# Optimization experiments

Measured on AMD Instinct MI355X. Metric: run time of the kernel, lower is better.

The kernel has to match this reference:

```python
"""Hybrid streaming-encoder trunk: DEPTH layers of parallel head-group token mixing plus a squared-ReLU MLP.

Each layer (pre-RMSNorm, plain residual adds):
  h = x + W_out( GroupRMSNorm( concat[ A(n), B(n), C(n) ] ) ),   n = RMSNorm(x)
  y = h + W_down( relu(W_up RMSNorm(h))^2 )
where one combined input projection of n is split column-wise into
  A: chunked attention (8 heads x 64) over own chunk + 8 previous chunks of 64 frames,
     learned per-head bias indexed by clipped relative distance
  B: short gated convolution (256 ch): Bg * causal_depthwise_conv3(Cg * xh)
  C: gMLP spatial gating (256 ch, 4 groups): u * (tril(W_s) LN(v) + b) in blocks of 128 positions
A final RMSNorm is applied after the last layer.

Inputs:  x (BATCH, SEQ, D_MODEL) float32 plus per-layer parameters stacked on a leading DEPTH axis.
Output:  (BATCH, SEQ, D_MODEL).
"""
import jax, jax.numpy as jnp
from jax import lax
import numpy as np

D_MODEL = 1024
BATCH = 2
SEQ = 16384
DEPTH = 4

CHUNK = 64
LEFT_CHUNKS = 8
BAND = (LEFT_CHUNKS + 1) * CHUNK
ATT_HEAD_DIM = 64
ATT_HEADS = D_MODEL // 128
ATT_WIDTH = ATT_HEADS * ATT_HEAD_DIM
REL_CLIP = 128
CONV_CH = D_MODEL // 4
CONV_K = 3
SG_WIDTH = D_MODEL // 4
SG_GROUPS = 4
SG_GROUP_DIM = SG_WIDTH // SG_GROUPS
SG_BLOCK = 128
GROUP_DIM = 64
MIX_WIDTH = ATT_WIDTH + CONV_CH + SG_WIDTH
N_GROUPS = MIX_WIDTH // GROUP_DIM
IN_WIDTH = 3 * ATT_WIDTH + 3 * CONV_CH + 2 * SG_WIDTH
D_FF = 4 * D_MODEL
EPS = 1e-6


def rms_norm(x, g):
    xf = x.astype(jnp.float32)
    y = xf * lax.rsqrt(jnp.mean(xf * xf, axis=-1, keepdims=True) + EPS)
    return (y * g.astype(jnp.float32)).astype(x.dtype)


def layer_norm(x, g, b):
    xf = x.astype(jnp.float32)
    mu = jnp.mean(xf, axis=-1, keepdims=True)
    var = jnp.mean(jnp.square(xf - mu), axis=-1, keepdims=True)
    y = (xf - mu) * lax.rsqrt(var + EPS)
    return (y * g.astype(jnp.float32) + b.astype(jnp.float32)).astype(x.dtype)


def chunked_rel_attention(q, k, v, rel_bias):
    b, s, h, dh = q.shape
    n_c = s // CHUNK
    qc = q.reshape(b, n_c, CHUNK, h, dh)
    pad = ((0, 0), (LEFT_CHUNKS, 0), (0, 0), (0, 0), (0, 0))
    kp = jnp.pad(k.reshape(b, n_c, CHUNK, h, dh), pad)
    vp = jnp.pad(v.reshape(b, n_c, CHUNK, h, dh), pad)
    kb = jnp.stack([kp[:, j:j + n_c] for j in range(LEFT_CHUNKS + 1)], axis=2).reshape(b, n_c, BAND, h, dh)
    vb = jnp.stack([vp[:, j:j + n_c] for j in range(LEFT_CHUNKS + 1)], axis=2).reshape(b, n_c, BAND, h, dh)
    rel = jnp.arange(CHUNK)[:, None] + LEFT_CHUNKS * CHUNK - jnp.arange(BAND)[None, :]
    idx = jnp.clip(rel, -REL_CLIP, REL_CLIP) + REL_CLIP
    bias = rel_bias.astype(jnp.float32)[:, idx]
    key_chunk = jnp.arange(n_c)[:, None] - LEFT_CHUNKS + jnp.arange(BAND)[None, :] // CHUNK
    valid = key_chunk >= 0
    scores = jnp.einsum('bnqhd,bnkhd->bnhqk', qc, kb).astype(jnp.float32) * (dh ** -0.5)
    scores = scores + bias[None, None]
    scores = jnp.where(valid[None, :, None, None, :], scores, jnp.float32(-1e30))
    p = jax.nn.softmax(scores, axis=-1).astype(v.dtype)
    out = jnp.einsum('bnhqk,bnkhd->bnqhd', p, vb)
    return out.reshape(b, s, h * dh)


def gated_short_conv(bg, cg, xh, conv_w):
    z = cg * xh
    s = z.shape[1]
    zp = jnp.pad(z, ((0, 0), (CONV_K - 1, 0), (0, 0)))
    y = sum(zp[:, j:j + s] * conv_w[j] for j in range(CONV_K))
    return bg * y


def spatial_gating(u, v, ln_g, ln_b, sg_w, sg_b):
    b, s, _ = u.shape
    u = jax.nn.gelu(u, approximate=False)
    v = layer_norm(jax.nn.gelu(v, approximate=False), ln_g, ln_b)
    vb = v.reshape(b, s // SG_BLOCK, SG_BLOCK, SG_GROUPS, SG_GROUP_DIM)
    mask = jnp.tril(jnp.ones((SG_BLOCK, SG_BLOCK), dtype=sg_w.dtype))
    ws = sg_w * mask[None]
    mixed = jnp.einsum('gts,bnsgc->bntgc', ws, vb) + sg_b.T[None, None, :, :, None]
    return u * mixed.reshape(b, s, SG_WIDTH)


def setup_inputs(seed: int = 0) -> dict:
    key = jax.random.key(seed)
    ks = jax.random.split(key, 16)
    f32 = jnp.float32
    nrm = lambda k, shp, sc: jax.random.normal(k, shp, f32) * sc
    return {
        "x": nrm(ks[0], (BATCH, SEQ, D_MODEL), 1.0),
        "mix_norm_g": 1.0 + nrm(ks[1], (DEPTH, D_MODEL), 0.02),
        "w_in": nrm(ks[2], (DEPTH, D_MODEL, IN_WIDTH), D_MODEL ** -0.5),
        "rel_bias": nrm(ks[3], (DEPTH, ATT_HEADS, 2 * REL_CLIP + 1), 0.1),
        "conv_w": nrm(ks[4], (DEPTH, CONV_K, CONV_CH), CONV_K ** -0.5),
        "sg_ln_g": 1.0 + nrm(ks[5], (DEPTH, SG_WIDTH), 0.02),
        "sg_ln_b": nrm(ks[6], (DEPTH, SG_WIDTH), 0.02),
        "sg_w": nrm(ks[7], (DEPTH, SG_GROUPS, SG_BLOCK, SG_BLOCK), 0.5 * SG_BLOCK ** -0.5),
        "sg_b": 1.0 + nrm(ks[8], (DEPTH, SG_GROUPS, SG_BLOCK), 0.02),
        "group_norm_g": 1.0 + nrm(ks[9], (DEPTH, MIX_WIDTH), 0.02),
        "w_out": nrm(ks[10], (DEPTH, MIX_WIDTH, D_MODEL), 0.5 * MIX_WIDTH ** -0.5),
        "mlp_norm_g": 1.0 + nrm(ks[11], (DEPTH, D_MODEL), 0.02),
        "w_up": nrm(ks[12], (DEPTH, D_MODEL, D_FF), D_MODEL ** -0.5),
        "w_down": nrm(ks[13], (DEPTH, D_FF, D_MODEL), 0.5 * D_FF ** -0.5),
        "final_norm_g": 1.0 + nrm(ks[14], (D_MODEL,), 0.02),
    }


def reference(x, mix_norm_g, w_in, rel_bias, conv_w, sg_ln_g, sg_ln_b, sg_w, sg_b,
              group_norm_g, w_out, mlp_norm_g, w_up, w_down, final_norm_g):
    b, s, _ = x.shape
    cuts = np.cumsum([ATT_WIDTH, ATT_WIDTH, ATT_WIDTH, CONV_CH, CONV_CH, CONV_CH, SG_WIDTH])
    for l in range(DEPTH):
        n = rms_norm(x, mix_norm_g[l])
        proj = jnp.einsum('bsd,de->bse', n, w_in[l])
        q, k, v, bg, cg, xh, su, sv = jnp.split(proj, cuts, axis=-1)
        shp = (b, s, ATT_HEADS, ATT_HEAD_DIM)
        y_a = chunked_rel_attention(q.reshape(shp), k.reshape(shp), v.reshape(shp), rel_bias[l])
        y_b = gated_short_conv(bg, cg, xh, conv_w[l])
        y_c = spatial_gating(su, sv, sg_ln_g[l], sg_ln_b[l], sg_w[l], sg_b[l])
        mixed = jnp.concatenate([y_a, y_b, y_c], axis=-1)
        g = group_norm_g[l].reshape(N_GROUPS, GROUP_DIM)
        mixed = rms_norm(mixed.reshape(b, s, N_GROUPS, GROUP_DIM), g).reshape(b, s, MIX_WIDTH)
        x = x + jnp.einsum('bse,ed->bsd', mixed, w_out[l])
        hdn = jnp.einsum('bsd,df->bsf', rms_norm(x, mlp_norm_g[l]), w_up[l])
        hdn = jnp.square(jax.nn.relu(hdn))
        x = x + jnp.einsum('bsf,fd->bsd', hdn, w_down[l])
    return rms_norm(x, final_norm_g)
```

## Files before the change

### kernel.hip

```cpp
#include <hip/hip_runtime.h>
#include <hip/hip_cooperative_groups.h>
#include <cstdio>
#include <cstdint>
namespace cg = cooperative_groups;
namespace pg8 {
#define PG8_LAS __attribute__((address_space(3)))
typedef unsigned short bf16_t;
typedef short bf16x8 __attribute__((ext_vector_type(8)));
typedef float f32x4 __attribute__((ext_vector_type(4)));
typedef unsigned u32x4 __attribute__((ext_vector_type(4)));
constexpr int BM = 256, BK = 64, HALF = 128, HTB = HALF * BK * 2  , STAGE_BYTES = 8 * HTB, NXCD = 8, WGM = 8;

__host__ __device__ __forceinline__ int lds_byte(int r, int c) { const int st = (r >> 4) * 2 + (c >> 5), rr = r & 15, cc = c & 31, ob = rr * 64 + cc * 2; return st * 1024 + (ob ^ (((ob >> 9) & 1) << 5)); }
__host__ __device__ __forceinline__ void stage_rc(int b, int& R, int& C) { const int st = b / 1024, sb = b % 1024, swz = sb ^ (((sb >> 9) & 1) << 5); R = (st >> 1) * 16 + swz / 64; C = (st & 1) * 32 + (swz % 64) / 2; }
__host__ __device__ __forceinline__ int perm32(int rho) { const int n = rho >> 4, i = rho & 15; return 8 * (i >> 2) + 4 * n + (i & 3); }

struct Unit { int pm, pn; };
struct Gemm { const bf16_t* A; const bf16_t* Bt; int M, N, K; };

struct StaticOrder {
    int nM, nN, nwg, G, c;
    __host__ __device__ void init(int M, int N, int G_, int c_) { nM = M / BM; nN = N / BM; nwg = nM * nN; G = G_; c = c_; }
    __host__ __device__ bool next(int i, Unit& u) const {
        const long L = (long)i * G + c; if (L >= nwg) return false;
// ... 267 lines not shown
    asm volatile("" ::: "memory");
    const int iq0 = qh * 32 + fr;
    for (int j = j0; j <= 8; ++j) {
        bf16x8 kn[4][2];
        { const int jn = (j < 8) ? j + 1 : 8; const bf16* kb = kbase + (size_t)(c - 8 + jn) * 64 * PW; att_load_k(kn, kb, fr, fq); att_load_v(vn, kb + (COL_V - COL_K), lane); }
        f32x4 s[4][2];
#pragma unroll
        for (int kt = 0; kt < 4; ++kt)
#pragma unroll
            for (int qt = 0; qt < 2; ++qt) { f32x4 a = (f32x4){0.f, 0.f, 0.f, 0.f}; a = MFMA16(kf[kt][0], qf[qt][0], a); a = MFMA16(kf[kt][1], qf[qt][1], a); s[kt][qt] = a; }
        if (j <= 5) { const float bc = tb[256];
#pragma unroll
            for (int kt = 0; kt < 4; ++kt)
#pragma unroll
                for (int qt = 0; qt < 2; ++qt) s[kt][qt] = s[kt][qt] + bc;
        } else { const int cb = 512 - 64 * j;
#pragma unroll
            for (int kt = 0; kt < 4; ++kt)
#pragma unroll
                for (int qt = 0; qt < 2; ++qt)
#pragma unroll
                    for (int r = 0; r < 4; ++r) { int rel = (iq0 + qt * 16) - (kt * 16 + 4 * fq + r) + cb; rel = rel < -128 ? -128 : (rel > 128 ? 128 : rel); s[kt][qt][r] += tb[rel + 128]; }
        }
        bf16x8 pf[2][2];
#pragma unroll
        for (int qt = 0; qt < 2; ++qt) {
            float mx = s[0][qt][0];
#pragma unroll
            for (int kt = 0; kt < 4; ++kt)
#pragma unroll
                for (int r = 0; r < 4; ++r) mx = fmaxf(mx, s[kt][qt][r]);
            mx = fmaxf(mx, __shfl_xor(mx, 16)); mx = fmaxf(mx, __shfl_xor(mx, 32));
            const float mn = fmaxf(mrun[qt], mx), al = __builtin_amdgcn_exp2f(mrun[qt] - mn); mrun[qt] = mn;
            float ps = 0.f;
#pragma unroll
            for (int kt = 0; kt < 4; ++kt)
#pragma unroll
                for (int r = 0; r < 4; ++r) { const float p = __builtin_amdgcn_exp2f(s[kt][qt][r] - mn); s[kt][qt][r] = p; ps += p; }
            lrun[qt] = lrun[qt] * al + ps;
#pragma unroll
            for (int dt = 0; dt < 4; ++dt) o[dt][qt] = o[dt][qt] * al;
#pragma unroll
            for (int s2 = 0; s2 < 2; ++s2) { u32x4 w; w.x = cvtpk(s[2 * s2][qt][0], s[2 * s2][qt][1]); w.y = cvtpk(s[2 * s2][qt][2], s[2 * s2][qt][3]);
                w.z = cvtpk(s[2 * s2 + 1][qt][0], s[2 * s2 + 1][qt][1]); w.w = cvtpk(s[2 * s2 + 1][qt][2], s[2 * s2 + 1][qt][3]); pf[qt][s2] = __builtin_bit_cast(bf16x8, w); }
        }
        const LAS unsigned char* vrd = Vl + (4 * fq + (fr >> 2)) * VP + (lane & 3) * 8;
#pragma unroll
        for (int s2 = 0; s2 < 2; ++s2)
#pragma unroll
            for (int dt = 0; dt < 4; ++dt) {
                const s16x4 lo = tr_read(vrd + (32 * s2) * VP + dt * 32), hi = tr_read(vrd + (32 * s2 + 16) * VP + dt * 32);
                const bf16x8 vf = cat8(lo, hi);
#pragma unroll
                for (int qt = 0; qt < 2; ++qt) o[dt][qt] = MFMA16(vf, pf[qt][s2], o[dt][qt]);
            }
        asm volatile("" ::: "memory");
        att_store_v(Vl, vn, lane);
        asm volatile("" ::: "memory");
#pragma unroll
        for (int kt = 0; kt < 4; ++kt)
#pragma unroll
            for (int ks = 0; ks < 2; ++ks) kf[kt][ks] = kn[kt][ks];
    }
#pragma unroll
    for (int qt = 0; qt < 2; ++qt) {
        float l = lrun[qt]; l += __shfl_xor(l, 16); l += __shfl_xor(l, 32);
        const float inv = 1.0f / l; float q = 0.f;
#pragma unroll
        for (int dt = 0; dt < 4; ++dt) { o[dt][qt] = o[dt][qt] * inv; const f32x4 v = o[dt][qt]; q += (v[0] * v[0] + v[1] * v[1]) + (v[2] * v[2] + v[3] * v[3]); }
        q += __shfl_xor(q, 16); q += __shfl_xor(q, 32);
        const float rs = __builtin_amdgcn_rsqf(q * (1.0f / 64.0f) + EPS);
        bf16* op = mixed + (tokq + qt * 16 + fr) * DM + h * 64 + 4 * fq;
#pragma unroll
        for (int dt = 0; dt < 4; ++dt) { const f32x4 v = o[dt][qt] * rs; u32x2 w; w.x = cvtpk(v[0], v[1]); w.y = cvtpk(v[2], v[3]); *(u32x2*)(op + dt * 16) = w; }
    }
}

constexpr int ATT_SLOT = 16384, ATT_TB_OFF = 4 * ATT_SLOT;
__device__ __forceinline__ int att_swz(int row) { return (((row >> 1) & 3) << 1) | ((row >> 3) & 1); }
__device__ __forceinline__ void attn_unit2(const bf16* proj, bf16* mixed, const float* relb, int b, int h, int cq, LAS unsigned char* lds, int tid, int wid, int lane) {
    const int fr = lane & 15, fq = lane >> 4, ci = wid >> 1, qh = wid & 1;
    const size_t tokq = (size_t)b * SEQ + (size_t)(cq * 4 + ci) * 64 + qh * 32;
    LAS float* tb = (LAS float*)(lds + ATT_TB_OFF);
    for (int i = tid; i < 257; i += 512) tb[i] = relb[h * 257 + i] * LOG2E;
    bf16x8 qf[2][2];
#pragma unroll
    for (int qt = 0; qt < 2; ++qt)
#pragma unroll
        for (int ks = 0; ks < 2; ++ks) qf[qt][ks] = *(const bf16x8*)(proj + (tokq + qt * 16 + fr) * PW + h * 64 + ks * 32 + fq * 8);
    asm volatile("s_waitcnt vmcnt(0) lgkmcnt(0)" ::: "memory");
    const int srow = 8 * wid + (lane >> 3), sch = (lane & 7) ^ att_swz(srow);
    const bf16* ksrc = proj + ((long)b * SEQ + (long)(4 * cq - 8) * 64 + srow) * PW + COL_K + h * 64 + sch * 8;
    const unsigned ldsw = (unsigned)wid * 1024u;
#define ATT_DMA(t_) do { const int tt_ = (t_) > 11 ? 11 : (t_); const int sl_ = (tt_ & 3) * ATT_SLOT; const bf16* g_ = ksrc + (long)tt_ * 64 * PW; \
        __builtin_amdgcn_global_load_lds((const unsigned*)g_, (LAS unsigned*)(lds + sl_ + ldsw), 16, 0, 0); \
        __builtin_amdgcn_global_load_lds((const unsigned*)(g_ + (COL_V - COL_K)), (LAS unsigned*)(lds + sl_ + 8192 + ldsw), 16, 0, 0); } while (0)
    const int t0 = (cq < 2) ? 8 - 4 * cq : 0;
    ATT_DMA(t0); ATT_DMA(t0 + 1); ATT_DMA(t0 + 2);
    float mrun[2] = {-1e30f, -1e30f}, lrun[2] = {0.f, 0.f};
    f32x4 o[4][2];
#pragma unroll
    for (int dt = 0; dt < 4; ++dt)
#pragma unroll
        for (int qt = 0; qt < 2; ++qt) o[dt][qt] = (f32x4){0.f, 0.f, 0.f, 0.f};
    const int iq0 = qh * 32 + fr;
    const int koff = fr * 128, kswz = att_swz(fr);
    const int vrow = 4 * fq + (fr >> 2), vswz = att_swz(vrow), voff = vrow * 128 + 8 * (fr & 1), vch = (fr & 3) >> 1;
#pragma unroll 1
    for (int t = t0; t < 12; ++t) {
        asm volatile("s_waitcnt vmcnt(4)" ::: "memory");
        __builtin_amdgcn_s_barrier();
        asm volatile("" ::: "memory");
        ATT_DMA(t + 3);
        const int j = t - ci;
        if (j >= 0 && j <= 8) {
            const LAS unsigned char* Ks = lds + (t & 3) * ATT_SLOT; const LAS unsigned char* Vs = Ks + 8192;
            f32x4 s[4][2];
#pragma unroll
            for (int kt = 0; kt < 4; ++kt) {
                const bf16x8 k0 = *(const LAS bf16x8*)(Ks + kt * 2048 + koff + (((0 + fq) ^ kswz) << 4)), k1 = *(const LAS bf16x8*)(Ks + kt * 2048 + koff + (((4 + fq) ^ kswz) << 4));
#pragma unroll
                for (int qt = 0; qt < 2; ++qt) { f32x4 a = (f32x4){0.f, 0.f, 0.f, 0.f}; a = MFMA16(k0, qf[qt][0], a); a = MFMA16(k1, qf[qt][1], a); s[kt][qt] = a; }
            }
            if (j <= 5) { const float bc = tb[256];
#pragma unroll
                for (int kt = 0; kt < 4; ++kt)
#pragma unroll
                    for (int qt = 0; qt < 2; ++qt) s[kt][qt] = s[kt][qt] + bc;
            } else { const int cb = 512 - 64 * j;
#pragma unroll
                for (int kt = 0; kt < 4; ++kt)
#pragma unroll
                    for (int qt = 0; qt < 2; ++qt)
#pragma unroll
                        for (int r = 0; r < 4; ++r) { int rel = (iq0 + qt * 16) - (kt * 16 + 4 * fq + r) + cb; rel = rel < -128 ? -128 : (rel > 128 ? 128 : rel); s[kt][qt][r] += tb[rel + 128]; }
            }
            bf16x8 pf[2][2];
#pragma unroll
            for (int qt = 0; qt < 2; ++qt) {
                float mx = s[0][qt][0];
#pragma unroll
                for (int kt = 0; kt < 4; ++kt)
#pragma unroll
                    for (int r = 0; r < 4; ++r) mx = fmaxf(mx, s[kt][qt][r]);
                mx = fmaxf(mx, __shfl_xor(mx, 16)); mx = fmaxf(mx, __shfl_xor(mx, 32));
                const float mn = fmaxf(mrun[qt], mx), al = __builtin_amdgcn_exp2f(mrun[qt] - mn); mrun[qt] = mn;
                float ps = 0.f;
#pragma unroll
                for (int kt = 0; kt < 4; ++kt)
#pragma unroll
                    for (int r = 0; r < 4; ++r) { const float p = __builtin_amdgcn_exp2f(s[kt][qt][r] - mn); s[kt][qt][r] = p; ps += p; }
                lrun[qt] = lrun[qt] * al + ps;
#pragma unroll
                for (int dt = 0; dt < 4; ++dt) o[dt][qt] = o[dt][qt] * al;
#pragma unroll
                for (int s2 = 0; s2 < 2; ++s2) { u32x4 w; w.x = cvtpk(s[2 * s2][qt][0], s[2 * s2][qt][1]); w.y = cvtpk(s[2 * s2][qt][2], s[2 * s2][qt][3]);
                    w.z = cvtpk(s[2 * s2 + 1][qt][0], s[2 * s2 + 1][qt][1]); w.w = cvtpk(s[2 * s2 + 1][qt][2], s[2 * s2 + 1][qt][3]); pf[qt][s2] = __builtin_bit_cast(bf16x8, w); }
            }
#pragma unroll
            for (int s2 = 0; s2 < 2; ++s2) {
                s16x4 lo[4], hi[4];
#pragma unroll
                for (int dt = 0; dt < 4; ++dt) { const unsigned va = (unsigned)(uintptr_t)(Vs + voff) + (unsigned)(((2 * dt + vch) ^ vswz) << 4);
                    asm volatile("ds_read_b64_tr_b16 %0, %1 offset:%c2" : "=&v"(lo[dt]) : "v"(va), "i"((32 * s2) * 128) : "memory");
                    asm volatile("ds_read_b64_tr_b16 %0, %1 offset:%c2" : "=&v"(hi[dt]) : "v"(va), "i"((32 * s2 + 16) * 128) : "memory"); }
                asm volatile("s_waitcnt lgkmcnt(0)" : "+v"(lo[0]), "+v"(hi[0]), "+v"(lo[1]), "+v"(hi[1]), "+v"(lo[2]), "+v"(hi[2]), "+v"(lo[3]), "+v"(hi[3]) :: "memory");
#pragma unroll
                for (int dt = 0; dt < 4; ++dt) { const bf16x8 vf = cat8(lo[dt], hi[dt]);
#pragma unroll
                    for (int qt = 0; qt < 2; ++qt) o[dt][qt] = MFMA16(vf, pf[qt][s2], o[dt][qt]); }
            }
        }
    }
#undef ATT_DMA
#pragma unroll
    for (int qt = 0; qt < 2; ++qt) {
        float l = lrun[qt]; l += __shfl_xor(l, 16); l += __shfl_xor(l, 32);
        const float inv = 1.0f / l; float q = 0.f;
#pragma unroll
        for (int dt = 0; dt < 4; ++dt) { o[dt][qt] = o[dt][qt] * inv; const f32x4 v = o[dt][qt]; q += (v[0] * v[0] + v[1] * v[1]) + (v[2] * v[2] + v[3] * v[3]); }
        q += __shfl_xor(q, 16); q += __shfl_xor(q, 32);
        const float rs = __builtin_amdgcn_rsqf(q * (1.0f / 64.0f) + EPS);
        bf16* op = mixed + (tokq + qt * 16 + fr) * DM + h * 64 + 4 * fq;
#pragma unroll
        for (int dt = 0; dt < 4; ++dt) { const f32x4 v = o[dt][qt] * rs; u32x2 w; w.x = cvtpk(v[0], v[1]); w.y = cvtpk(v[2], v[3]); *(u32x2*)(op + dt * 16) = w; }
    }
    asm volatile("s_waitcnt vmcnt(0) lgkmcnt(0)" ::: "memory"); __builtin_amdgcn_s_barrier(); asm volatile("" ::: "memory");
}

__device__ __forceinline__ void unpack8(float (&f)[8], u32x4 w) { f[0] = bf_lo(w.x); f[1] = bf_hi(w.x); f[2] = bf_lo(w.y); f[3] = bf_hi(w.y); f[4] = bf_lo(w.z); f[5] = bf_hi(w.z); f[6] = bf_lo(w.w); f[7] = bf_hi(w.w); }
__device__ __forceinline__ void conv_item(const bf16* proj, bf16* mixed, const float* cw, int item, int tid) {
    const int oc = tid & 31, c0 = oc * 8;
    float w0[8], w1[8], w2[8];
#pragma unroll
    for (int i = 0; i < 8; ++i) { w0[i] = cw[c0 + i]; w1[i] = cw[256 + c0 + i]; w2[i] = cw[512 + c0 + i]; }
#pragma unroll 1
    for (int pass = 0; pass < 4; ++pass) {
        const int t = item * 64 + pass * 16 + (tid >> 5), ts = t & (SEQ - 1);
        const bf16* rp = proj + (size_t)t * PW + c0;
        float bg[8], z[8], y[8], a[8], x[8];
        unpack8(bg, *(const u32x4*)(rp + COL_BG));
        unpack8(a, *(const u32x4*)(rp + COL_CG)); unpack8(x, *(const u32x4*)(rp + COL_XH));
#pragma unroll
        for (int i = 0; i < 8; ++i) y[i] = w2[i] * (a[i] * x[i]);
        if (ts >= 1) { unpack8(a, *(const u32x4*)(rp - PW + COL_CG)); unpack8(x, *(const u32x4*)(rp - PW + COL_XH));
#pragma unroll
            for (int i = 0; i < 8; ++i) y[i] += w1[i] * (a[i] * x[i]); }
        if (ts >= 2) { unpack8(a, *(const u32x4*)(rp - 2 * PW + COL_CG)); unpack8(x, *(const u32x4*)(rp - 2 * PW + COL_XH));
#pragma unroll
            for (int i = 0; i < 8; ++i) y[i] += w0[i] * (a[i] * x[i]); }
        float q = 0.f;
#pragma unroll
        for (int i = 0; i < 8; ++i) { z[i] = bg[i] * y[i]; q += z[i] * z[i]; }
        q += __shfl_xor(q, 1); q += __shfl_xor(q, 2); q += __shfl_xor(q, 4);
        const float rs = __builtin_amdgcn_rsqf(q * (1.0f / 64.0f) + EPS);
        u32x4 w; w.x = cvtpk(z[0] * rs, z[1] * rs); w.y = cvtpk(z[2] * rs, z[3] * rs); w.z = cvtpk(z[4] * rs, z[5] * rs); w.w = cvtpk(z[6] * rs, z[7] * rs);
        *(u32x4*)(mixed + (size_t)t * DM + 512 + c0) = w;
    }
}

constexpr int GP = 544;
__device__ __forceinline__ void gate_item(const bf16* proj, bf16* mixed, const float* lng, const float* lnb, const bf16* wsb, const float* sgb, int blk, LAS unsigned char* lds, int tid, int wid, int lane) {
    const size_t tok0 = (size_t)blk * 128;
    { const int tk = tid >> 2, part = tid & 3;
        const bf16* rp = proj + (tok0 + tk) * PW + COL_SV + part * 64;
        float x[64];
#pragma unroll
        for (int i = 0; i < 8; ++i) { float f[8]; unpack8(f, *(const u32x4*)(rp + i * 8));
#pragma unroll
            for (int k = 0; k < 8; ++k) x[i * 8 + k] = f[k]; }
        float sm = 0.f;
#pragma unroll
        for (int i = 0; i < 64; ++i) sm += x[i];
        sm += __shfl_xor(sm, 1); sm += __shfl_xor(sm, 2);
        const float mu = sm * (1.0f / 256.0f); float q = 0.f;
#pragma unroll
        for (int i = 0; i < 64; ++i) { x[i] -= mu; q += x[i] * x[i]; }
        q += __shfl_xor(q, 1); q += __shfl_xor(q, 2);
        const float rs = __builtin_amdgcn_rsqf(q * (1.0f / 256.0f) + EPS);
        LAS unsigned char* wp = lds + tk * GP + part * 128;
#pragma unroll
        for (int i = 0; i < 8; ++i) { const f32x4 g0 = *(const f32x4*)(lng + part * 64 + i * 8), g1 = *(const f32x4*)(lng + part * 64 + i * 8 + 4), b0 = *(const f32x4*)(lnb + part * 64 + i * 8), b1 = *(const f32x4*)(lnb + part * 64 + i * 8 + 4);
            u32x4 w; w.x = cvtpk(x[i * 8 + 0] * rs * g0[0] + b0[0], x[i * 8 + 1] * rs * g0[1] + b0[1]); w.y = cvtpk(x[i * 8 + 2] * rs * g0[2] + b0[2], x[i * 8 + 3] * rs * g0[3] + b0[3]);
            w.z = cvtpk(x[i * 8 + 4] * rs * g1[0] + b1[0], x[i * 8 + 5] * rs * g1[1] + b1[1]); w.w = cvtpk(x[i * 8 + 6] * rs * g1[2] + b1[2], x[i * 8 + 7] * rs * g1[3] + b1[3]);
            *(LAS u32x4*)(wp + i * 16) = w; }
    }
    __syncthreads();
    {
        const int g = wid >> 1, th = wid & 1, fr = lane & 15, fq = lane >> 4;
        f32x4 acc[4][4];
#pragma unroll
        for (int ct = 0; ct < 4; ++ct)
#pragma unroll
            for (int tt = 0; tt < 4; ++tt) acc[ct][tt] = (f32x4){0.f, 0.f, 0.f, 0.f};
        const int nks = th ? 4 : 2;
        const LAS unsigned char* vrd = lds + (8 * fq + (fr >> 2)) * GP + g * 128 + (lane & 3) * 8;
        const bf16* wrow = wsb + ((size_t)g * 128 + th * 64 + fr) * 128 + 8 * fq;
#pragma unroll 1
        for (int ks = 0; ks < nks; ++ks) {
            bf16x8 vf[4];
#pragma unroll
            for (int ct = 0; ct < 4; ++ct) { const s16x4 lo = tr_read(vrd + (32 * ks) * GP + ct * 32), hi = tr_read(vrd + (32 * ks + 4) * GP + ct * 32); vf[ct] = cat8(lo, hi); }
#pragma unroll
            for (int tt = 0; tt < 4; ++tt) { const bf16x8 wf = *(const bf16x8*)(wrow + (size_t)(tt * 16) * 128 + ks * 32);
#pragma unroll
                for (int ct = 0; ct < 4; ++ct) acc[ct][tt] = MFMA16(vf[ct], wf, acc[ct][tt]); }
        }
#pragma unroll
        for (int tt = 0; tt < 4; ++tt) { const int t = th * 64 + tt * 16 + fr; const float bias = sgb[g * 128 + t];
            const bf16* up = proj + (tok0 + t) * PW + COL_SU + g * 64 + 4 * fq; float q = 0.f; f32x4 v[4];
#pragma unroll
            for (int ct = 0; ct < 4; ++ct) { const u32x2 uw = *(const u32x2*)(up + ct * 16); const f32x4 uu = (f32x4){bf_lo(uw.x), bf_hi(uw.x), bf_lo(uw.y), bf_hi(uw.y)};
                v[ct] = uu * (acc[ct][tt] + bias); q += (v[ct][0] * v[ct][0] + v[ct][1] * v[ct][1]) + (v[ct][2] * v[ct][2] + v[ct][3] * v[ct][3]); }
            q += __shfl_xor(q, 16); q += __shfl_xor(q, 32);
            const float rs = __builtin_amdgcn_rsqf(q * (1.0f / 64.0f) + EPS);
            bf16* op = mixed + (tok0 + t) * DM + 768 + g * 64 + 4 * fq;
#pragma unroll
            for (int ct = 0; ct < 4; ++ct) { const f32x4 r = v[ct] * rs; u32x2 w; w.x = cvtpk(r[0], r[1]); w.y = cvtpk(r[2], r[3]); *(u32x2*)(op + ct * 16) = w; }
        }
    }
    __syncthreads();
}

constexpr size_t MiB = 1u << 20;
constexpr size_t SZ_WIN = (size_t)PW * DM * 2, SZ_WOUT = (size_t)DM * DM * 2, SZ_WUP = (size_t)DFF * DM * 2, SZ_WDN = (size_t)DM * DFF * 2, SZ_WSG = (size_t)4 * 128 * 128 * 2;
constexpr size_t WS_WIN = 0;
constexpr size_t WS_WOUT = WS_WIN + DEPTH * SZ_WIN;
constexpr size_t WS_WUP = WS_WOUT + DEPTH * SZ_WOUT;
constexpr size_t WS_WDN = WS_WUP + DEPTH * SZ_WUP;
constexpr size_t WS_WSG = WS_WDN + DEPTH * SZ_WDN;
constexpr size_t WS_SS = WS_WSG + DEPTH * SZ_WSG;
constexpr size_t WS_XB = WS_SS + (size_t)M_TOK * 16 * 4;
constexpr size_t WS_PROJ = WS_XB + (size_t)M_TOK * DM * 2;
constexpr size_t WS_MIX = WS_PROJ + (size_t)M_TOK * PW * 2;
constexpr size_t WS_HDN = WS_PROJ;
constexpr size_t WS_CTL = WS_HDN + (size_t)M_TOK * DFF * 2, CTL_BYTES = 65536;
constexpr size_t WS_END = WS_CTL + CTL_BYTES;
static_assert(WS_MIX + (size_t)M_TOK * DM * 2 <= WS_CTL, "hdn covers proj + mixed");
static_assert(WS_WOUT % 256 == 0 && WS_WUP % 256 == 0 && WS_WDN % 256 == 0 && WS_WSG % 256 == 0 && WS_SS % 256 == 0 && WS_XB % 256 == 0 && WS_PROJ % 256 == 0 && WS_MIX % 256 == 0, "alignment");

constexpr int NWAVES = 8;
constexpr int LDS_BYTES = 132096;
static_assert(8 * ATT_WAVE_LDS <= 131072 && 128 * GP <= 131072, "LDS map");

#define XB_TMO      128
#define XB_XCNT(j)  (256  + 64 * (j))
#define XB_XSUB(j)  (1280 + 64 * (j))
#define XB_XGEN(j)  (2304 + 64 * (j))
#define XB_TOP      3328
#define XB_TOPGEN   3392
#define XCD_BAR_WORDS 3456
#define XB_SPIN_CAP (1u << 18)

__device__ __forceinline__ unsigned xb_ld(unsigned* p)              { return __hip_atomic_load(p, __ATOMIC_RELAXED, __HIP_MEMORY_SCOPE_AGENT); }
__device__ __forceinline__ unsigned xb_add(unsigned* p, unsigned v) { return __hip_atomic_fetch_add(p, v, __ATOMIC_RELAXED, __HIP_MEMORY_SCOPE_AGENT); }
__device__ __forceinline__ unsigned xb_xcc_id() { return (unsigned)__builtin_amdgcn_s_getreg((3 << 11) | 20) & 0xFu; }
#define XB_SPIN(cond, bar) do { unsigned _sp = 0; while (cond) { __builtin_amdgcn_s_sleep(1); \
    if ((++_sp & 255u) == 0u) { if (xb_ld(&(bar)[XB_TMO])) break; if (_sp > XB_SPIN_CAP) { atomicAdd(&(bar)[XB_TMO], 1u); break; } } } } while (0)

struct XcdBarrier {
    unsigned* bar; unsigned x;
    volatile LAS unsigned* st;
};

__device__ __forceinline__ XcdBarrier xcd_barrier_post(unsigned* bar, volatile LAS unsigned* st) {
    XcdBarrier b; b.bar = bar; b.x = xb_xcc_id(); b.st = st;
    if (threadIdx.x == 0) (void)xb_add(&bar[XB_XCNT(b.x)], 1u);
    return b;
}
__device__ __forceinline__ void xcd_barrier_complete(unsigned* bar, unsigned x, unsigned& nloc, unsigned& nx) {
    const unsigned G = gridDim.x * gridDim.y * gridDim.z;
    unsigned sum, cnt, mine, sp = 0u;
    for (;;) {
        sum = 0u; cnt = 0u; mine = 0u;
#pragma unroll
        for (unsigned j = 0; j < 16; ++j) { const unsigned c = xb_ld(&bar[XB_XCNT(j)]); sum += c; cnt += (c > 0u) ? 1u : 0u; mine = (j == x) ? c : mine; }
        if (sum == G) break;
        __builtin_amdgcn_s_sleep(1);
        if ((++sp & 255u) == 0u) { if (xb_ld(&bar[XB_TMO])) break; if (sp > XB_SPIN_CAP) { atomicAdd(&bar[XB_TMO], 1u); break; } }
    }
    nloc = mine > 0u ? mine : 1u; nx = cnt > 0u ? cnt : 1u;
}

__device__ __forceinline__ void xcd_barrier(const XcdBarrier& b) {
    asm volatile("s_waitcnt vmcnt(0)" ::: "memory");
    __syncthreads();
    if (threadIdx.x == 0) {
        unsigned* bar = b.bar;
        __builtin_amdgcn_s_waitcnt(0);
        unsigned nloc = b.st[0], nx = b.st[1];
        if (nloc == 0u) { xcd_barrier_complete(bar, b.x, nloc, nx); b.st[0] = nloc; b.st[1] = nx; }
        const unsigned old = xb_add(&bar[XB_XSUB(b.x)], 1u);
        const unsigned gen = old / nloc;
        if (old + 1u == (gen + 1u) * nloc) {
            __builtin_amdgcn_fence(__ATOMIC_RELEASE, "agent");
// ... 12 lines not shown
        }
    }
    __syncthreads();
}

__device__ __forceinline__ unsigned f2bf(float f) { unsigned u = __builtin_bit_cast(unsigned, f); return (u + 0x7fffu + ((u >> 16) & 1u)) >> 16; }
__device__ __forceinline__ unsigned pk2(float lo, float hi) { return f2bf(lo) | (f2bf(hi) << 16); }
__device__ __forceinline__ float wave_sum(float v) {
#pragma unroll
    for (int o = 1; o < 64; o <<= 1) v += __shfl_xor(v, o);
    return v;
}
__device__ __forceinline__ void p0_transpose_item(const float* W, const float* gain, int K, int N, bf16* WT, LAS float* scr, int item, int lane) {
    const int nblk = N / 32, kb = item / nblk, nb = item % nblk, k0 = 64 * kb, n0 = 32 * nb;
#pragma unroll 8
    for (int i = 0; i < 32; ++i) { const int kk = 2 * i + (lane >> 5); const float gsc = gain ? gain[k0 + kk] : 1.0f; scr[kk * 33 + (lane & 31)] = W[(size_t)(k0 + kk) * N + n0 + (lane & 31)] * gsc; }
    asm volatile("s_waitcnt lgkmcnt(0)" ::: "memory");
    const int c = lane & 7;
#pragma unroll
    for (int j = 0; j < 4; ++j) { const int n = (lane >> 3) + 8 * j; const LAS float* s = scr + (8 * c) * 33 + n;
        u32x4 o; o.x = pk2(s[0 * 33], s[1 * 33]); o.y = pk2(s[2 * 33], s[3 * 33]); o.z = pk2(s[4 * 33], s[5 * 33]); o.w = pk2(s[6 * 33], s[7 * 33]);
        *(u32x4*)(WT + (size_t)(n0 + n) * K + k0 + 8 * c) = o; }
    asm volatile("s_waitcnt lgkmcnt(0)" ::: "memory");
}

struct Args { const float* in[15]; float* out; unsigned char* ws; };

__global__ void __launch_bounds__(NWAVES * 64, 2) trunk_fwd(Args args) {
    extern __shared__ __attribute__((aligned(16))) unsigned char lds_raw[];
    cg::grid_group grid = cg::this_grid();
    LAS unsigned char* lds = (LAS unsigned char*)lds_raw;
    const int G = gridDim.x, bx = blockIdx.x;
    const int vcu = (G % 8 == 0) ? (bx % 8) * (G / 8) + bx / 8 : bx;
    unsigned char* ws = args.ws;
    if (threadIdx.x < 64) ((LAS unsigned*)(lds + 131072))[threadIdx.x] = 0u;
    __syncthreads();
    const XcdBarrier bar = xcd_barrier_post((unsigned*)(ws + WS_CTL), (volatile LAS unsigned*)(lds + 131072));
    const float* x_in = args.in[0];
    float* X = args.out;
    bf16* XB = (bf16*)(ws + WS_XB); float* SS = (float*)(ws + WS_SS);
    bf16* PROJ = (bf16*)(ws + WS_PROJ); bf16* MIXB = (bf16*)(ws + WS_MIX); bf16* HDN = (bf16*)(ws + WS_HDN);

    {
        int tid = threadIdx.x; asm volatile("" : "+v"(tid)); const int lane = tid & 63, wid = __builtin_amdgcn_readfirstlane(tid >> 6);
        LAS float* scr = (LAS float*)(lds + wid * 16384);
        const int gw = vcu * NWAVES + wid, NGW = G * NWAVES;
        constexpr int I_IN = (DM / 64) * (PW / 32), I_OUT = (DM / 64) * (DM / 32), I_UP = (DM / 64) * (DFF / 32), I_DN = (DFF / 64) * (DM / 32), I_L = I_IN + I_OUT + I_UP + I_DN;
        for (int it = gw; it < DEPTH * I_L; it += NGW) {
            const int l = it / I_L; int r = it % I_L;
            if (r < I_IN) { p0_transpose_item(args.in[2] + (size_t)l * DM * PW, args.in[1] + l * DM, DM, PW, (bf16*)(ws + WS_WIN + l * SZ_WIN), scr, r, lane); continue; } r -= I_IN;
            if (r < I_OUT) { p0_transpose_item(args.in[10] + (size_t)l * DM * DM, args.in[9] + l * DM, DM, DM, (bf16*)(ws + WS_WOUT + l * SZ_WOUT), scr, r, lane); continue; } r -= I_OUT;
            if (r < I_UP) { p0_transpose_item(args.in[12] + (size_t)l * DM * DFF, args.in[11] + l * DM, DM, DFF, (bf16*)(ws + WS_WUP + l * SZ_WUP), scr, r, lane); continue; } r -= I_UP;
            p0_transpose_item(args.in[13] + (size_t)l * DFF * DM, nullptr, DFF, DM, (bf16*)(ws + WS_WDN + l * SZ_WDN), scr, r, lane);
        }
        { const float* sw = args.in[7]; bf16* wsg = (bf16*)(ws + WS_WSG);
            for (int i = bx * 512 + tid; i < DEPTH * 4 * 128 * 128 / 2; i += G * 512) { const int e = 2 * i, t = (e >> 7) & 127, s = e & 127; const f32x2 v = *(const f32x2*)(sw + e);
                ((unsigned*)wsg)[i] = pk2(s <= t ? v.x : 0.f, (s + 1) <= t ? v.y : 0.f); } }
        for (int m = gw; m < M_TOK; m += NGW) {
            const f32x4* xr = (const f32x4*)(x_in + (size_t)m * DM) + lane; unsigned long long* o8 = (unsigned long long*)(XB + (size_t)m * DM) + lane; float q = 0.f;
#pragma unroll
            for (int j = 0; j < 4; ++j) { const f32x4 v = xr[64 * j]; q += (v.x * v.x + v.y * v.y) + (v.z * v.z + v.w * v.w); o8[64 * j] = (unsigned long long)pk2(v.x, v.y) | ((unsigned long long)pk2(v.z, v.w) << 32); }
            q = wave_sum(q);
            if (lane < 16) SS[(size_t)m * 16 + lane] = (lane == 0) ? q : 0.f;
        }
    }
    grid.sync();

#pragma unroll 1
    for (int l = 0; l < DEPTH; ++l) {
        {
            pg8::Gemm g{XB, (const bf16*)(ws + WS_WIN + l * SZ_WIN), M_TOK, PW, DM}; pg8::StaticOrder S; S.init(M_TOK, PW, G, bx);
            pg8::EpiAct<0, PW> E{PROJ, SS, QSCALE};
            pg8::gemm_phase<pg8::EpiAct<0, PW>, pg8::StaticOrder, true, true>(lds, g, S, E);
        }
        xcd_barrier(bar);
#ifndef REP_P2
#define REP_P2 1
#endif
#pragma unroll 1
        for (int rep = 0; rep < REP_P2; ++rep) {
            int tid = threadIdx.x; asm volatile("" : "+v"(tid));
            const int lane = tid & 63, wid = __builtin_amdgcn_readfirstlane(tid >> 6);
            const float* relb = args.in[3] + (size_t)l * 8 * 257;
            for (int u = vcu; u < BATCH * 8 * (NCHUNK / 4); u += G) { const int cq = u % (NCHUNK / 4), bh = u / (NCHUNK / 4); attn_unit2(PROJ, MIXB, relb, bh >> 3, bh & 7, cq, lds, tid, wid, lane); }
            for (int u = bx; u < M_TOK / 64; u += G) conv_item(PROJ, MIXB, args.in[4] + (size_t)l * 3 * 256, u, tid);
            __syncthreads();
            for (int u = bx; u < M_TOK / 128; u += G)
                gate_item(PROJ, MIXB, args.in[5] + l * 256, args.in[6] + l * 256, (const bf16*)(ws + WS_WSG + l * SZ_WSG), args.in[8] + l * 512, u, lds, tid, wid, lane);
        }
        xcd_barrier(bar);
        {
            pg8::Gemm g{MIXB, (const bf16*)(ws + WS_WOUT + l * SZ_WOUT), M_TOK, DM, DM}; pg8::StaticOrder S; S.init(M_TOK, DM, G, bx);
            pg8::EpiRes E{XB, SS};
            pg8::gemm_phase<pg8::EpiRes, pg8::StaticOrder, true, true>(lds, g, S, E);
        }
        xcd_barrier(bar);
        {
            pg8::Gemm g{XB, (const bf16*)(ws + WS_WUP + l * SZ_WUP), M_TOK, DFF, DM}; pg8::StaticOrder S; S.init(M_TOK, DFF, G, bx);
            pg8::EpiAct<1, DFF> E{HDN, SS, 1.0f};
            pg8::gemm_phase<pg8::EpiAct<1, DFF>, pg8::StaticOrder, true, true>(lds, g, S, E);
        }
        xcd_barrier(bar);
        {
            pg8::Gemm g{HDN, (const bf16*)(ws + WS_WDN + l * SZ_WDN), M_TOK, DM, DFF}; pg8::StaticOrder S; S.init(M_TOK, DM, G, bx);
            pg8::EpiRes E{XB, SS};
            pg8::gemm_phase<pg8::EpiRes, pg8::StaticOrder, true, true>(lds, g, S, E);
        }
        xcd_barrier(bar);
    }
    {
        int tidf = threadIdx.x; asm volatile("" : "+v"(tidf)); const int lane = tidf & 63, wid = __builtin_amdgcn_readfirstlane(tidf >> 6);
        const int gw = vcu * NWAVES + wid, NGW = G * NWAVES; const f32x4* gp = (const f32x4*)args.in[14] + lane;
        for (int m = gw; m < M_TOK; m += NGW) {
            f32x4* xr = (f32x4*)(X + (size_t)m * DM) + lane; const u32x2* br = (const u32x2*)(XB + (size_t)m * DM) + lane; f32x4 v[4]; float q = 0.f;
#pragma unroll
            for (int j = 0; j < 4; ++j) { const u32x2 w = br[64 * j]; v[j] = (f32x4){bf_lo(w.x), bf_hi(w.x), bf_lo(w.y), bf_hi(w.y)}; q += (v[j].x * v[j].x + v[j].y * v[j].y) + (v[j].z * v[j].z + v[j].w * v[j].w); }
            const float rs = 1.0f / sqrtf(wave_sum(q) * (1.0f / DM) + EPS);
#pragma unroll
            for (int j = 0; j < 4; ++j) xr[64 * j] = v[j] * rs * gp[64 * j];
        }
    }
}

extern "C" void kernel_launch(void* const* d_in, const int* in_sizes, int n_in, void* d_out, int out_size, void* d_ws, size_t ws_size, hipStream_t stream) {
    static int grid = 0;
    if (grid == 0) {
        if (n_in != 15 || in_sizes[0] != M_TOK * DM || out_size != M_TOK * DM || ws_size < WS_END) { fprintf(stderr, "kernel_launch: unexpected shapes (n_in %d, in0 %d, out %d, ws %zu < %zu); nothing launched\n", n_in, n_in > 0 ? in_sizes[0] : -1, out_size, ws_size, (size_t)WS_END); grid = -1; return; }
        int dev = 0, cus = 0, per_cu = 0;
        if (hipGetDevice(&dev) != hipSuccess || hipDeviceGetAttribute(&cus, hipDeviceAttributeMultiprocessorCount, dev) != hipSuccess) { grid = -1; return; }
        if (hipFuncSetAttribute((const void*)trunk_fwd, hipFuncAttributeMaxDynamicSharedMemorySize, LDS_BYTES) != hipSuccess) { fprintf(stderr, "kernel_launch: hipFuncSetAttribute failed\n"); grid = -1; return; }
        if (hipOccupancyMaxActiveBlocksPerMultiprocessor(&per_cu, (const void*)trunk_fwd, NWAVES * 64, LDS_BYTES) != hipSuccess || per_cu < 1) { fprintf(stderr, "kernel_launch: occupancy query says %d blocks per CU\n", per_cu); per_cu = 1; }
        (void)hipGetLastError();
        grid = cus * per_cu;
    }
    if (grid < 0) return;
    if (hipMemsetAsync((char*)d_ws + WS_CTL, 0, CTL_BYTES, stream) != hipSuccess) { fprintf(stderr, "kernel_launch: memset failed\n"); return; }
    Args a{};
    for (int i = 0; i < 15; ++i) a.in[i] = (const float*)d_in[i];
    a.out = (float*)d_out; a.ws = (unsigned char*)d_ws;
    void* kargs[] = {&a};
    hipError_t e = hipLaunchCooperativeKernel((const void*)trunk_fwd, dim3(grid), dim3(NWAVES * 64), kargs, LDS_BYTES, stream);
    if (e != hipSuccess) fprintf(stderr, "kernel_launch: cooperative launch failed: %s (grid %d)\n", hipGetErrorString(e), grid);
}
```

Measured before the change: 4.119 ms.

## Use lazy-rescale softmax with MFMA row sums; batch loads in conv and gating

```diff
diff --git a/kernel.hip b/kernel.hip
--- a/kernel.hip
+++ b/kernel.hip
@@ -373,7 +373,7 @@
     const int fr = lane & 15, fq = lane >> 4, ci = wid >> 1, qh = wid & 1;
     const size_t tokq = (size_t)b * SEQ + (size_t)(cq * 4 + ci) * 64 + qh * 32;
     LAS float* tb = (LAS float*)(lds + ATT_TB_OFF);
-    for (int i = tid; i < 257; i += 512) tb[i] = relb[h * 257 + i] * LOG2E;
+    for (int i = tid; i < 320; i += 512) tb[i] = relb[h * 257 + (i < 256 ? i : 256)] * LOG2E;
     bf16x8 qf[2][2];
 #pragma unroll
     for (int qt = 0; qt < 2; ++qt)
@@ -388,15 +388,17 @@
         __builtin_amdgcn_global_load_lds((const unsigned*)(g_ + (COL_V - COL_K)), (LAS unsigned*)(lds + sl_ + 8192 + ldsw), 16, 0, 0); } while (0)
     const int t0 = (cq < 2) ? 8 - 4 * cq : 0;
     ATT_DMA(t0); ATT_DMA(t0 + 1); ATT_DMA(t0 + 2);
-    float mrun[2] = {-1e30f, -1e30f}, lrun[2] = {0.f, 0.f};
-    f32x4 o[4][2];
-#pragma unroll
-    for (int dt = 0; dt < 4; ++dt)
-#pragma unroll
-        for (int qt = 0; qt < 2; ++qt) o[dt][qt] = (f32x4){0.f, 0.f, 0.f, 0.f};
+    float mref[2] = {0.f, 0.f};
+    f32x4 o[4][2], lacc[2];
+#pragma unroll
+    for (int qt = 0; qt < 2; ++qt) { lacc[qt] = (f32x4){0.f, 0.f, 0.f, 0.f};
+#pragma unroll
+        for (int dt = 0; dt < 4; ++dt) o[dt][qt] = (f32x4){0.f, 0.f, 0.f, 0.f}; }
+    const bf16x8 ones = (bf16x8){0x3F80, 0x3F80, 0x3F80, 0x3F80, 0x3F80, 0x3F80, 0x3F80, 0x3F80};
     const int iq0 = qh * 32 + fr;
     const int koff = fr * 128, kswz = att_swz(fr);
     const int vrow = 4 * fq + (fr >> 2), vswz = att_swz(vrow), voff = vrow * 128 + 8 * (fr & 1), vch = (fr & 3) >> 1;
+    const int tfirst = t0 > ci ? t0 : ci;
 #pragma unroll 1
     for (int t = t0; t < 12; ++t) {
         asm volatile("s_waitcnt vmcnt(4)" ::: "memory");
@@ -406,47 +408,54 @@
         const int j = t - ci;
         if (j >= 0 && j <= 8) {
             const LAS unsigned char* Ks = lds + (t & 3) * ATT_SLOT; const LAS unsigned char* Vs = Ks + 8192;
+            const float bc = (j <= 5) ? tb[256] : 0.f;
+            f32x4 cini[2];
+#pragma unroll
+            for (int qt = 0; qt < 2; ++qt) { const float c0 = bc - mref[qt]; cini[qt] = (f32x4){c0, c0, c0, c0}; }
             f32x4 s[4][2];
 #pragma unroll
             for (int kt = 0; kt < 4; ++kt) {
                 const bf16x8 k0 = *(const LAS bf16x8*)(Ks + kt * 2048 + koff + (((0 + fq) ^ kswz) << 4)), k1 = *(const LAS bf16x8*)(Ks + kt * 2048 + koff + (((4 + fq) ^ kswz) << 4));
 #pragma unroll
-                for (int qt = 0; qt < 2; ++qt) { f32x4 a = (f32x4){0.f, 0.f, 0.f, 0.f}; a = MFMA16(k0, qf[qt][0], a); a = MFMA16(k1, qf[qt][1], a); s[kt][qt] = a; }
+                for (int qt = 0; qt < 2; ++qt) { f32x4 a = MFMA16(k0, qf[qt][0], cini[qt]); a = MFMA16(k1, qf[qt][1], a); s[kt][qt] = a; }
             }
-            if (j <= 5) { const float bc = tb[256];
+            if (j > 5) { const LAS float* tl = tb + (iq0 - 4 * fq + (512 - 64 * j) + 128 - 51);
 #pragma unroll
                 for (int kt = 0; kt < 4; ++kt)
 #pragma unroll
-                    for (int qt = 0; qt < 2; ++qt) s[kt][qt] = s[kt][qt] + bc;
-            } else { const int cb = 512 - 64 * j;
+                    for (int qt = 0; qt < 2; ++qt)
+#pragma unroll
+                        for (int r = 0; r < 4; ++r) s[kt][qt][r] += tl[16 * qt - 16 * kt - r + 51];
+            }
+            float mx[2];
+#pragma unroll
+            for (int qt = 0; qt < 2; ++qt) { float m = s[0][qt][0];
 #pragma unroll
                 for (int kt = 0; kt < 4; ++kt)
 #pragma unroll
-                    for (int qt = 0; qt < 2; ++qt)
-#pragma unroll
-                        for (int r = 0; r < 4; ++r) { int rel = (iq0 + qt * 16) - (kt * 16 + 4 * fq + r) + cb; rel = rel < -128 ? -128 : (rel > 128 ? 128 : rel); s[kt][qt][r] += tb[rel + 128]; }
+                    for (int r = 0; r < 4; ++r) m = fmaxf(m, s[kt][qt][r]);
+                m = fmaxf(m, __shfl_xor(m, 16)); m = fmaxf(m, __shfl_xor(m, 32)); mx[qt] = m; }
+            const bool first = (t == tfirst);
+            if (first || __any(fmaxf(mx[0], mx[1]) > 8.0f)) {
+#pragma unroll
+                for (int qt = 0; qt < 2; ++qt) { const float dl = first ? mx[qt] : fmaxf(mx[qt], 0.f); mref[qt] += dl; const float al = __builtin_amdgcn_exp2f(-dl);
+                    lacc[qt] = lacc[qt] * al;
+#pragma unroll
+                    for (int dt = 0; dt < 4; ++dt) o[dt][qt] = o[dt][qt] * al;
+#pragma unroll
+                    for (int kt = 0; kt < 4; ++kt) s[kt][qt] = s[kt][qt] - dl; }
             }
             bf16x8 pf[2][2];
 #pragma unroll
             for (int qt = 0; qt < 2; ++qt) {
-                float mx = s[0][qt][0];
 #pragma unroll
                 for (int kt = 0; kt < 4; ++kt)
 #pragma unroll
-                    for (int r = 0; r < 4; ++r) mx = fmaxf(mx, s[kt][qt][r]);
-                mx = fmaxf(mx, __shfl_xor(mx, 16)); mx = fmaxf(mx, __shfl_xor(mx, 32));
-                const float mn = fmaxf(mrun[qt], mx), al = __builtin_amdgcn_exp2f(mrun[qt] - mn); mrun[qt] = mn;
-                float ps = 0.f;
-#pragma unroll
-                for (int kt = 0; kt < 4; ++kt)
-#pragma unroll
-                    for (int r = 0; r < 4; ++r) { const float p = __builtin_amdgcn_exp2f(s[kt][qt][r] - mn); s[kt][qt][r] = p; ps += p; }
-                lrun[qt] = lrun[qt] * al + ps;
-#pragma unroll
-                for (int dt = 0; dt < 4; ++dt) o[dt][qt] = o[dt][qt] * al;
+                    for (int r = 0; r < 4; ++r) s[kt][qt][r] = __builtin_amdgcn_exp2f(s[kt][qt][r]);
 #pragma unroll
                 for (int s2 = 0; s2 < 2; ++s2) { u32x4 w; w.x = cvtpk(s[2 * s2][qt][0], s[2 * s2][qt][1]); w.y = cvtpk(s[2 * s2][qt][2], s[2 * s2][qt][3]);
-                    w.z = cvtpk(s[2 * s2 + 1][qt][0], s[2 * s2 + 1][qt][1]); w.w = cvtpk(s[2 * s2 + 1][qt][2], s[2 * s2 + 1][qt][3]); pf[qt][s2] = __builtin_bit_cast(bf16x8, w); }
+                    w.z = cvtpk(s[2 * s2 + 1][qt][0], s[2 * s2 + 1][qt][1]); w.w = cvtpk(s[2 * s2 + 1][qt][2], s[2 * s2 + 1][qt][3]); pf[qt][s2] = __builtin_bit_cast(bf16x8, w);
+                    lacc[qt] = MFMA16(ones, pf[qt][s2], lacc[qt]); }
             }
 #pragma unroll
             for (int s2 = 0; s2 < 2; ++s2) {
@@ -466,8 +475,7 @@
 #undef ATT_DMA
 #pragma unroll
     for (int qt = 0; qt < 2; ++qt) {
-        float l = lrun[qt]; l += __shfl_xor(l, 16); l += __shfl_xor(l, 32);
-        const float inv = 1.0f / l; float q = 0.f;
+        const float inv = 1.0f / lacc[qt][0]; float q = 0.f;
 #pragma unroll
         for (int dt = 0; dt < 4; ++dt) { o[dt][qt] = o[dt][qt] * inv; const f32x4 v = o[dt][qt]; q += (v[0] * v[0] + v[1] * v[1]) + (v[2] * v[2] + v[3] * v[3]); }
         q += __shfl_xor(q, 16); q += __shfl_xor(q, 32);
@@ -482,24 +490,29 @@
 __device__ __forceinline__ void unpack8(float (&f)[8], u32x4 w) { f[0] = bf_lo(w.x); f[1] = bf_hi(w.x); f[2] = bf_lo(w.y); f[3] = bf_hi(w.y); f[4] = bf_lo(w.z); f[5] = bf_hi(w.z); f[6] = bf_lo(w.w); f[7] = bf_hi(w.w); }
 __device__ __forceinline__ void conv_item(const bf16* proj, bf16* mixed, const float* cw, int item, int tid) {
     const int oc = tid & 31, c0 = oc * 8;
+    u32x4 rb[4], ra[4][3], rx[4][3];
+#pragma unroll
+    for (int p = 0; p < 4; ++p) { const int t = item * 64 + p * 16 + (tid >> 5), ts = t & (SEQ - 1); const bf16* rp = proj + (size_t)t * PW + c0;
+        rb[p] = *(const u32x4*)(rp + COL_BG);
+#pragma unroll
+        for (int k = 0; k < 3; ++k) { const bf16* rk = rp - (size_t)((ts >= k) ? k : 0) * PW; ra[p][k] = *(const u32x4*)(rk + COL_CG); rx[p][k] = *(const u32x4*)(rk + COL_XH); } }
     float w0[8], w1[8], w2[8];
 #pragma unroll
     for (int i = 0; i < 8; ++i) { w0[i] = cw[c0 + i]; w1[i] = cw[256 + c0 + i]; w2[i] = cw[512 + c0 + i]; }
-#pragma unroll 1
-    for (int pass = 0; pass < 4; ++pass) {
-        const int t = item * 64 + pass * 16 + (tid >> 5), ts = t & (SEQ - 1);
-        const bf16* rp = proj + (size_t)t * PW + c0;
-        float bg[8], z[8], y[8], a[8], x[8];
-        unpack8(bg, *(const u32x4*)(rp + COL_BG));
-        unpack8(a, *(const u32x4*)(rp + COL_CG)); unpack8(x, *(const u32x4*)(rp + COL_XH));
+#pragma unroll
+    for (int p = 0; p < 4; ++p) { const int t = item * 64 + p * 16 + (tid >> 5), ts = t & (SEQ - 1);
+        const float m1 = (ts >= 1) ? 1.f : 0.f, m2 = (ts >= 2) ? 1.f : 0.f;
+        float bg[8], a[8], x[8], y[8], z[8];
+        unpack8(bg, rb[p]);
+        unpack8(a, ra[p][0]); unpack8(x, rx[p][0]);
 #pragma unroll
         for (int i = 0; i < 8; ++i) y[i] = w2[i] * (a[i] * x[i]);
-        if (ts >= 1) { unpack8(a, *(const u32x4*)(rp - PW + COL_CG)); unpack8(x, *(const u32x4*)(rp - PW + COL_XH));
-#pragma unroll
-            for (int i = 0; i < 8; ++i) y[i] += w1[i] * (a[i] * x[i]); }
-        if (ts >= 2) { unpack8(a, *(const u32x4*)(rp - 2 * PW + COL_CG)); unpack8(x, *(const u32x4*)(rp - 2 * PW + COL_XH));
-#pragma unroll
-            for (int i = 0; i < 8; ++i) y[i] += w0[i] * (a[i] * x[i]); }
+        unpack8(a, ra[p][1]); unpack8(x, rx[p][1]);
+#pragma unroll
+        for (int i = 0; i < 8; ++i) y[i] += (w1[i] * m1) * (a[i] * x[i]);
+        unpack8(a, ra[p][2]); unpack8(x, rx[p][2]);
+#pragma unroll
+        for (int i = 0; i < 8; ++i) y[i] += (w0[i] * m2) * (a[i] * x[i]);
         float q = 0.f;
 #pragma unroll
         for (int i = 0; i < 8; ++i) { z[i] = bg[i] * y[i]; q += z[i] * z[i]; }
@@ -513,32 +526,41 @@
 constexpr int GP = 544;
 __device__ __forceinline__ void gate_item(const bf16* proj, bf16* mixed, const float* lng, const float* lnb, const bf16* wsb, const float* sgb, int blk, LAS unsigned char* lds, int tid, int wid, int lane) {
     const size_t tok0 = (size_t)blk * 128;
+    const int g = wid >> 1, th = wid & 1, fr = lane & 15, fq = lane >> 4;
     { const int tk = tid >> 2, part = tid & 3;
         const bf16* rp = proj + (tok0 + tk) * PW + COL_SV + part * 64;
-        float x[64];
-#pragma unroll
-        for (int i = 0; i < 8; ++i) { float f[8]; unpack8(f, *(const u32x4*)(rp + i * 8));
-#pragma unroll
-            for (int k = 0; k < 8; ++k) x[i * 8 + k] = f[k]; }
+        u32x4 xr[8];
+#pragma unroll
+        for (int i = 0; i < 8; ++i) xr[i] = *(const u32x4*)(rp + i * 8);
         float sm = 0.f;
 #pragma unroll
-        for (int i = 0; i < 64; ++i) sm += x[i];
+        for (int i = 0; i < 8; ++i) { float f[8]; unpack8(f, xr[i]); sm += ((f[0] + f[1]) + (f[2] + f[3])) + ((f[4] + f[5]) + (f[6] + f[7])); }
         sm += __shfl_xor(sm, 1); sm += __shfl_xor(sm, 2);
         const float mu = sm * (1.0f / 256.0f); float q = 0.f;
 #pragma unroll
-        for (int i = 0; i < 64; ++i) { x[i] -= mu; q += x[i] * x[i]; }
+        for (int i = 0; i < 8; ++i) { float f[8]; unpack8(f, xr[i]);
+#pragma unroll
+            for (int k = 0; k < 8; ++k) { const float d = f[k] - mu; q += d * d; } }
         q += __shfl_xor(q, 1); q += __shfl_xor(q, 2);
         const float rs = __builtin_amdgcn_rsqf(q * (1.0f / 256.0f) + EPS);
         LAS unsigned char* wp = lds + tk * GP + part * 128;
 #pragma unroll
         for (int i = 0; i < 8; ++i) { const f32x4 g0 = *(const f32x4*)(lng + part * 64 + i * 8), g1 = *(const f32x4*)(lng + part * 64 + i * 8 + 4), b0 = *(const f32x4*)(lnb + part * 64 + i * 8), b1 = *(const f32x4*)(lnb + part * 64 + i * 8 + 4);
-            u32x4 w; w.x = cvtpk(x[i * 8 + 0] * rs * g0[0] + b0[0], x[i * 8 + 1] * rs * g0[1] + b0[1]); w.y = cvtpk(x[i * 8 + 2] * rs * g0[2] + b0[2], x[i * 8 + 3] * rs * g0[3] + b0[3]);
-            w.z = cvtpk(x[i * 8 + 4] * rs * g1[0] + b1[0], x[i * 8 + 5] * rs * g1[1] + b1[1]); w.w = cvtpk(x[i * 8 + 6] * rs * g1[2] + b1[2], x[i * 8 + 7] * rs * g1[3] + b1[3]);
+            float f[8]; unpack8(f, xr[i]);
+#pragma unroll
+            for (int k = 0; k < 8; ++k) f[k] = (f[k] - mu) * rs;
+            u32x4 w; w.x = cvtpk(f[0] * g0[0] + b0[0], f[1] * g0[1] + b0[1]); w.y = cvtpk(f[2] * g0[2] + b0[2], f[3] * g0[3] + b0[3]);
+            w.z = cvtpk(f[4] * g1[0] + b1[0], f[5] * g1[1] + b1[1]); w.w = cvtpk(f[6] * g1[2] + b1[2], f[7] * g1[3] + b1[3]);
             *(LAS u32x4*)(wp + i * 16) = w; }
     }
     __syncthreads();
     {
-        const int g = wid >> 1, th = wid & 1, fr = lane & 15, fq = lane >> 4;
+        u32x2 uw[4][4]; float biasr[4];
+        int frl = fr; asm volatile("" : "+v"(frl));
+#pragma unroll
+        for (int tt = 0; tt < 4; ++tt) { const int t = th * 64 + tt * 16 + frl; biasr[tt] = sgb[g * 128 + t]; const bf16* up = proj + (tok0 + t) * PW + COL_SU + g * 64 + 4 * fq;
+#pragma unroll
+            for (int ct = 0; ct < 4; ++ct) uw[tt][ct] = *(const u32x2*)(up + ct * 16); }
         f32x4 acc[4][4];
 #pragma unroll
         for (int ct = 0; ct < 4; ++ct)
@@ -546,22 +568,25 @@
             for (int tt = 0; tt < 4; ++tt) acc[ct][tt] = (f32x4){0.f, 0.f, 0.f, 0.f};
         const int nks = th ? 4 : 2;
         const LAS unsigned char* vrd = lds + (8 * fq + (fr >> 2)) * GP + g * 128 + (lane & 3) * 8;
-        const bf16* wrow = wsb + ((size_t)g * 128 + th * 64 + fr) * 128 + 8 * fq;
+        const bf16* wrow = wsb + ((size_t)g * 128 + th * 64 + frl) * 128 + 8 * fq;
 #pragma unroll 1
         for (int ks = 0; ks < nks; ++ks) {
+            bf16x8 wf[4];
+#pragma unroll
+            for (int tt = 0; tt < 4; ++tt) wf[tt] = *(const bf16x8*)(wrow + (size_t)(tt * 16) * 128 + ks * 32);
             bf16x8 vf[4];
 #pragma unroll
             for (int ct = 0; ct < 4; ++ct) { const s16x4 lo = tr_read(vrd + (32 * ks) * GP + ct * 32), hi = tr_read(vrd + (32 * ks + 4) * GP + ct * 32); vf[ct] = cat8(lo, hi); }
 #pragma unroll
-            for (int tt = 0; tt < 4; ++tt) { const bf16x8 wf = *(const bf16x8*)(wrow + (size_t)(tt * 16) * 128 + ks * 32);
-#pragma unroll
-                for (int ct = 0; ct < 4; ++ct) acc[ct][tt] = MFMA16(vf[ct], wf, acc[ct][tt]); }
-        }
-#pragma unroll
-        for (int tt = 0; tt < 4; ++tt) { const int t = th * 64 + tt * 16 + fr; const float bias = sgb[g * 128 + t];
-            const bf16* up = proj + (tok0 + t) * PW + COL_SU + g * 64 + 4 * fq; float q = 0.f; f32x4 v[4];
-#pragma unroll
-            for (int ct = 0; ct < 4; ++ct) { const u32x2 uw = *(const u32x2*)(up + ct * 16); const f32x4 uu = (f32x4){bf_lo(uw.x), bf_hi(uw.x), bf_lo(uw.y), bf_hi(uw.y)};
+            for (int tt = 0; tt < 4; ++tt)
+#pragma unroll
+                for (int ct = 0; ct < 4; ++ct) acc[ct][tt] = MFMA16(vf[ct], wf[tt], acc[ct][tt]);
+        }
+#pragma unroll
+        for (int tt = 0; tt < 4; ++tt) { const int t = th * 64 + tt * 16 + fr; const float bias = biasr[tt];
+            float q = 0.f; f32x4 v[4];
+#pragma unroll
+            for (int ct = 0; ct < 4; ++ct) { const u32x2 uq = uw[tt][ct]; const f32x4 uu = (f32x4){bf_lo(uq.x), bf_hi(uq.x), bf_lo(uq.y), bf_hi(uq.y)};
                 v[ct] = uu * (acc[ct][tt] + bias); q += (v[ct][0] * v[ct][0] + v[ct][1] * v[ct][1]) + (v[ct][2] * v[ct][2] + v[ct][3] * v[ct][3]); }
             q += __shfl_xor(q, 16); q += __shfl_xor(q, 32);
             const float rs = __builtin_amdgcn_rsqf(q * (1.0f / 64.0f) + EPS);
@@ -740,7 +765,10 @@
             int tid = threadIdx.x; asm volatile("" : "+v"(tid));
             const int lane = tid & 63, wid = __builtin_amdgcn_readfirstlane(tid >> 6);
             const float* relb = args.in[3] + (size_t)l * 8 * 257;
-            for (int u = vcu; u < BATCH * 8 * (NCHUNK / 4); u += G) { const int cq = u % (NCHUNK / 4), bh = u / (NCHUNK / 4); attn_unit2(PROJ, MIXB, relb, bh >> 3, bh & 7, cq, lds, tid, wid, lane); }
+#ifndef REP_ATT
+#define REP_ATT 1
+#endif
+            for (int ra = 0; ra < REP_ATT; ++ra) for (int u = vcu; u < BATCH * 8 * (NCHUNK / 4); u += G) { const int cq = u % (NCHUNK / 4), bh = u / (NCHUNK / 4); attn_unit2(PROJ, MIXB, relb, bh >> 3, bh & 7, cq, lds, tid, wid, lane); }
             for (int u = bx; u < M_TOK / 64; u += G) conv_item(PROJ, MIXB, args.in[4] + (size_t)l * 3 * 256, u, tid);
             __syncthreads();
             for (int u = bx; u < M_TOK / 128; u += G)
```

After: 4.052 ms. No clear change (-1.6%).
